# Performance work log

Measured on AMD Instinct MI355X. Metric: run time of the kernel, lower is better.

## Reference

```python
"""Two-layer interleaved hybrid decoder trunk with per-sequence adaLN conditioning.

Layer i uses token mixer (i mod 2): 0 = DSA-style sparse attention (lightning indexer,
top-k key selection, gathered GQA attention with QK-norm and rotary), 1 = LFM2-style
short gated convolution. Every token mixer is followed by a dense SwiGLU FFN. Every
sub-layer is pre-RMSNorm with adaLN shift/scale/gate computed from c.

Inputs:
  x          (BATCH, SEQ, D_MODEL) float32  residual stream
  c          (BATCH, D_MODEL)      float32  per-sequence conditioning vector
  positions  (BATCH, SEQ)          int32    absolute positions used by rotary
  parameters as built in setup_inputs()
Output:
  (BATCH, SEQ, D_MODEL) float32
"""
import math
import jax, jax.numpy as jnp
from jax import lax

D_MODEL = 1024
BATCH = 4
SEQ = 8192
DEPTH = 2

N_MIXERS = 2
N_HEADS = 16
HEAD_DIM = 64
N_KV_HEADS = 4
GROUP = N_HEADS // N_KV_HEADS
IDX_HEADS = 8
IDX_DIM = 64
TOPK_MAX = 256
Q_BLOCK = 128
ROPE_THETA = 10000.0
CONV_WIDTH = 3
FFN_HIDDEN = int(math.ceil(8 * D_MODEL / 3 / 256) * 256)
NORM_EPS = 1e-6
N_A = (DEPTH + 1) // 2
N_B = DEPTH // 2

Q_COLS = N_HEADS * HEAD_DIM
K_COLS = N_KV_HEADS * HEAD_DIM
V_COLS = N_KV_HEADS * HEAD_DIM
QI_COLS = IDX_HEADS * IDX_DIM
KI_COLS = IDX_DIM
WI_COLS = IDX_HEADS
ATTN_IN_COLS = Q_COLS + K_COLS + V_COLS + QI_COLS + KI_COLS + WI_COLS


def _rmsnorm(x, g):
    xf = x.astype(jnp.float32)
    y = xf * lax.rsqrt(jnp.mean(xf * xf, axis=-1, keepdims=True) + NORM_EPS)
    return (y * g.astype(jnp.float32)).astype(x.dtype)


def _layernorm(x, g, b):
    xf = x.astype(jnp.float32)
    mu = jnp.mean(xf, axis=-1, keepdims=True)
    var = jnp.mean(jnp.square(xf - mu), axis=-1, keepdims=True)
    y = (xf - mu) * lax.rsqrt(var + NORM_EPS)
    return (y * g.astype(jnp.float32) + b.astype(jnp.float32)).astype(x.dtype)


def _rope(x, pos):
    d = x.shape[-1]
    half = d // 2
    inv_freq = ROPE_THETA ** (-(jnp.arange(half, dtype=jnp.float32) * 2.0 / d))
    ang = pos.astype(jnp.float32)[..., None] * inv_freq
    cos = jnp.cos(ang)[:, :, None, :]
    sin = jnp.sin(ang)[:, :, None, :]
    xf = x.astype(jnp.float32)
    x1, x2 = xf[..., :half], xf[..., half:]
    out = jnp.concatenate([x1 * cos - x2 * sin, x2 * cos + x1 * sin], axis=-1)
    return out.astype(x.dtype)


def _dsa_mixer(h, positions, w_in, q_norm_g, k_norm_g, idx_k_ln_g, idx_k_ln_b, w_out):
    Bn, T, _ = h.shape
    proj = h @ w_in
    o0 = 0
    q = proj[..., o0:o0 + Q_COLS].reshape(Bn, T, N_HEADS, HEAD_DIM); o0 += Q_COLS
    k = proj[..., o0:o0 + K_COLS].reshape(Bn, T, N_KV_HEADS, HEAD_DIM); o0 += K_COLS
    v = proj[..., o0:o0 + V_COLS].reshape(Bn, T, N_KV_HEADS, HEAD_DIM); o0 += V_COLS
    qi = proj[..., o0:o0 + QI_COLS].reshape(Bn, T, IDX_HEADS, IDX_DIM); o0 += QI_COLS
    ki = proj[..., o0:o0 + KI_COLS]; o0 += KI_COLS
    wi = proj[..., o0:o0 + WI_COLS]

    q = _rope(_rmsnorm(q, q_norm_g), positions)
    k = _rope(_rmsnorm(k, k_norm_g), positions)
    qi = _rope(qi, positions)
    ki = _rope(_layernorm(ki, idx_k_ln_g, idx_k_ln_b)[:, :, None, :], positions)[:, :, 0, :]
    wi = wi * (IDX_HEADS ** -0.5 * IDX_DIM ** -0.5)

    topk = min(TOPK_MAX, T // 4)
    n_blk = T // Q_BLOCK
    key_idx = jnp.arange(T)
    scale = HEAD_DIM ** -0.5

    def to_blocks(a):
        return jnp.moveaxis(a.reshape(Bn, n_blk, Q_BLOCK, *a.shape[2:]), 1, 0)

    def block_fn(args):
        qb, qib, wib, start = args
        t_idx = start + jnp.arange(Q_BLOCK)
        s = jnp.einsum('bqhd,bsd->bqhs', qib, ki)
        score = jnp.einsum('bqhs,bqh->bqs', jax.nn.relu(s), wib).astype(jnp.float32)
        causal = key_idx[None, :] <= t_idx[:, None]
        score = jnp.where(causal[None], score, -jnp.inf)
        _, sel = lax.top_k(score, topk)
        sel_ok = sel <= t_idx[None, :, None]
        kg = jax.vmap(lambda a, i: a[i])(k, sel)
        vg = jax.vmap(lambda a, i: a[i])(v, sel)
        qg = qb.reshape(Bn, Q_BLOCK, N_KV_HEADS, GROUP, HEAD_DIM)
        logits = jnp.einsum('bqgrd,bqkgd->bqgrk', qg, kg).astype(jnp.float32) * scale
        logits = jnp.where(sel_ok[:, :, None, None, :], logits, -1e30)
        p = jax.nn.softmax(logits, axis=-1).astype(vg.dtype)
        o = jnp.einsum('bqgrk,bqkgd->bqgrd', p, vg)
        return o.reshape(Bn, Q_BLOCK, N_HEADS * HEAD_DIM)

    starts = jnp.arange(n_blk) * Q_BLOCK
    o = lax.map(block_fn, (to_blocks(q), to_blocks(qi), to_blocks(wi), starts))
    o = jnp.moveaxis(o, 0, 1).reshape(Bn, T, N_HEADS * HEAD_DIM)
    return o @ w_out


def _short_conv_mixer(h, w_in, conv_w, w_out):
    proj = h @ w_in
    b_gate, c_gate, u = jnp.split(proj, 3, axis=-1)
    z = c_gate * u
    z = lax.conv_general_dilated(
        z, conv_w[:, None, :].astype(z.dtype),
        window_strides=(1,), padding=[(CONV_WIDTH - 1, 0)],
        dimension_numbers=('NWC', 'WIO', 'NWC'),
        feature_group_count=z.shape[-1])
    return (b_gate * z) @ w_out


def _swiglu(h, w_gate, w_up, w_down):
    return (jax.nn.silu(h @ w_gate) * (h @ w_up)) @ w_down


def setup_inputs(seed: int = 0) -> dict:
    key = jax.random.key(seed)
    ks = jax.random.split(key, 20)
    D = D_MODEL

    def nrm(k, shape, s):
        return jax.random.normal(k, shape, dtype=jnp.float32) * s

    x = nrm(ks[0], (BATCH, SEQ, D), 1.0)
    c = nrm(ks[1], (BATCH, D), 1.0)
    positions = (jnp.arange(SEQ, dtype=jnp.int32)[None, :]
                 + jax.random.randint(ks[2], (BATCH, 1), 0, 1024, dtype=jnp.int32))
    ada_w = nrm(ks[3], (DEPTH, D, 6 * D), 0.5 * D ** -0.5)
    ada_b = nrm(ks[4], (DEPTH, 6 * D), 0.02)
    norm1_g = 1.0 + nrm(ks[5], (DEPTH, D), 0.02)
    norm2_g = 1.0 + nrm(ks[6], (DEPTH, D), 0.02)
    attn_w_in = nrm(ks[7], (N_A, D, ATTN_IN_COLS), D ** -0.5)
    attn_q_norm_g = 1.0 + nrm(ks[8], (N_A, HEAD_DIM), 0.02)
    attn_k_norm_g = 1.0 + nrm(ks[9], (N_A, HEAD_DIM), 0.02)
    idx_k_ln_g = 1.0 + nrm(ks[10], (N_A, IDX_DIM), 0.02)
    idx_k_ln_b = nrm(ks[11], (N_A, IDX_DIM), 0.02)
    attn_w_out = nrm(ks[12], (N_A, N_HEADS * HEAD_DIM, D), (N_HEADS * HEAD_DIM) ** -0.5)
    conv_w_in = nrm(ks[13], (N_B, D, 3 * D), D ** -0.5)
    conv_w = nrm(ks[14], (N_B, CONV_WIDTH, D), CONV_WIDTH ** -0.5)
    conv_w_out = nrm(ks[15], (N_B, D, D), D ** -0.5)
    ffn_w_gate = nrm(ks[16], (DEPTH, D, FFN_HIDDEN), D ** -0.5)
    ffn_w_up = nrm(ks[17], (DEPTH, D, FFN_HIDDEN), D ** -0.5)
    ffn_w_down = nrm(ks[18], (DEPTH, FFN_HIDDEN, D), FFN_HIDDEN ** -0.5)
    return {"x": x, "c": c, "positions": positions,
            "ada_w": ada_w, "ada_b": ada_b, "norm1_g": norm1_g, "norm2_g": norm2_g,
            "attn_w_in": attn_w_in, "attn_q_norm_g": attn_q_norm_g,
            "attn_k_norm_g": attn_k_norm_g, "idx_k_ln_g": idx_k_ln_g,
            "idx_k_ln_b": idx_k_ln_b, "attn_w_out": attn_w_out,
            "conv_w_in": conv_w_in, "conv_w": conv_w, "conv_w_out": conv_w_out,
            "ffn_w_gate": ffn_w_gate, "ffn_w_up": ffn_w_up, "ffn_w_down": ffn_w_down}


def reference(x, c, positions, ada_w, ada_b, norm1_g, norm2_g,
              attn_w_in, attn_q_norm_g, attn_k_norm_g, idx_k_ln_g, idx_k_ln_b, attn_w_out,
              conv_w_in, conv_w, conv_w_out, ffn_w_gate, ffn_w_up, ffn_w_down):
    c_act = jax.nn.silu(c)
    for i in range(DEPTH):
        mod = c_act @ ada_w[i] + ada_b[i]
        sh1, sc1, g1, sh2, sc2, g2 = [m[:, None, :] for m in jnp.split(mod, 6, axis=-1)]
        h = _rmsnorm(x, norm1_g[i]) * (1.0 + sc1) + sh1
        if i % N_MIXERS == 0:
            j = i // N_MIXERS
            y = _dsa_mixer(h, positions, attn_w_in[j], attn_q_norm_g[j], attn_k_norm_g[j],
                           idx_k_ln_g[j], idx_k_ln_b[j], attn_w_out[j])
        else:
            j = i // N_MIXERS
            y = _short_conv_mixer(h, conv_w_in[j], conv_w[j], conv_w_out[j])
        x = x + g1 * y
        h = _rmsnorm(x, norm2_g[i]) * (1.0 + sc2) + sh2
        x = x + g2 * _swiglu(h, ffn_w_gate[i], ffn_w_up[i], ffn_w_down[i])
    return x
```

## Files before the change

kernel.hip:

```cpp
#include <hip/hip_runtime.h>
#include <hip/hip_cooperative_groups.h>
#include <cstdio>
#include <cstdint>
#include <cmath>
namespace cg = cooperative_groups;
namespace pg8 {
#define PG8_LAS __attribute__((address_space(3)))
typedef unsigned short bf16_t;
typedef short bf16x8 __attribute__((ext_vector_type(8)));
typedef float f32x4 __attribute__((ext_vector_type(4)));
typedef unsigned u32x4 __attribute__((ext_vector_type(4)));
constexpr int BM = 256, BK = 64, HALF = 128, HTB = HALF * BK * 2  , STAGE_BYTES = 8 * HTB, NXCD = 8, WGM = 8;

__host__ __device__ __forceinline__ int lds_byte(int r, int c) { const int st = (r >> 4) * 2 + (c >> 5), rr = r & 15, cc = c & 31, ob = rr * 64 + cc * 2; return st * 1024 + (ob ^ (((ob >> 9) & 1) << 5)); }
__host__ __device__ __forceinline__ void stage_rc(int b, int& R, int& C) { const int st = b / 1024, sb = b % 1024, swz = sb ^ (((sb >> 9) & 1) << 5); R = (st >> 1) * 16 + swz / 64; C = (st & 1) * 32 + (swz % 64) / 2; }
__host__ __device__ __forceinline__ int perm32(int rho) { const int n = rho >> 4, i = rho & 15; return 8 * (i >> 2) + 4 * n + (i & 3); }

struct Unit { int pm, pn; };
struct Gemm { const bf16_t* A; const bf16_t* Bt; int M, N, K; };

struct StaticOrder {
    int nM, nN, nwg, G, c;
    __host__ __device__ void init(int M, int N, int G_, int c_) { nM = M / BM; nN = N / BM; nwg = nM * nN; G = G_; c = c_; }
    __host__ __device__ bool next(int i, Unit& u) const {
// ... 228 lines not shown
    const float* wg; const float* wu; const float* wd;
    float* out; unsigned char* ws;
    float inv_freq[32];
};

__device__ __forceinline__ float bf2f(unsigned v) { return __builtin_bit_cast(float, v << 16); }
__device__ __forceinline__ unsigned f2bf(float f) { unsigned u = __builtin_bit_cast(unsigned, f); return (u + 0x7fffu + ((u >> 16) & 1u)) >> 16; }
__device__ __forceinline__ unsigned pk2(float lo, float hi) { return pg8::cvt_pk_bf16(lo, hi); }
__device__ __forceinline__ float wave_sum(float v) {
#pragma unroll
    for (int o = 1; o < 64; o <<= 1) v += __shfl_xor(v, o);
    return v;
}

__device__ __forceinline__ void sincos_ang(float ang, float& s, float& c);
struct EpiAttnIn {
    static constexpr bool PERM = true, AFTER_DRAIN = false;
    bf16* O; int ldc; unsigned char* ws;
    __device__ __forceinline__ void operator()(const pg8::f32x4 (&acc)[2][2][4][2], const pg8::Unit& u, int wr, int wc, int fr, int fq) const {
        const int row0 = u.pm * 256 + wr * 64 + fr;
        bf16* Kb = (bf16*)(ws + WS_K); bf16* Vb = (bf16*)(ws + WS_V); bf16* KIb = (bf16*)(ws + WS_KI); float* WIb = (float*)(ws + WS_WI);
        const float* invf = (const float*)(ws + WS_INVF);
        if (u.pn == 5) {
#pragma unroll
            for (int ai = 0; ai < 2; ++ai)
#pragma unroll
                for (int m = 0; m < 4; ++m) { bf16* rowp = Vb + (size_t)(row0 + ai * 128 + m * 16) * 256 + wc * 64 + 8 * fq;
#pragma unroll
                    for (int bj = 0; bj < 2; ++bj) { const pg8::f32x4 v0 = acc[ai][bj][m][0], v1 = acc[ai][bj][m][1];
                        v4u w; w.x = pk2(v0[0], v0[1]); w.y = pk2(v0[2], v0[3]); w.z = pk2(v1[0], v1[1]); w.w = pk2(v1[2], v1[3]);
                        *(v4u*)(rowp + bj * 32) = w; } }
            return;
        }
        if (u.pn == 8 && wc >= 2) return;
        if (u.pn == 8 && wc == 1) {
            if (fq == 0) {
#pragma unroll
                for (int ai = 0; ai < 2; ++ai)
#pragma unroll
                    for (int m = 0; m < 4; ++m) { float* wp = WIb + (size_t)(row0 + ai * 128 + m * 16) * 8;
                        *(f32x4*)wp = acc[ai][0][m][0] * 0.04419417382415922f; *(f32x4*)(wp + 4) = acc[ai][0][m][1] * 0.04419417382415922f; }
            }
            return;
        }
        if (u.pn == 6 || u.pn == 7) {
            float fq8[8];
#pragma unroll
            for (int e = 0; e < 8; ++e) fq8[e] = invf[8 * fq + e];
            const int* posq = (const int*)((const unsigned long long*)(ws + WS_INVF + 256))[0];
#pragma unroll
            for (int ai = 0; ai < 2; ++ai)
#pragma unroll
                for (int m = 0; m < 4; ++m) { const int row = row0 + ai * 128 + m * 16; const float posf = (float)posq[row]; float ol[8], oh[8];
#pragma unroll
                    for (int e = 0; e < 8; ++e) { const float xl = bf2f(f2bf(acc[ai][0][m][e >> 2][e & 3])), xh = bf2f(f2bf(acc[ai][1][m][e >> 2][e & 3])); float sn, cs; sincos_ang(posf * fq8[e], sn, cs);
                        ol[e] = xl * cs - xh * sn; oh[e] = xh * cs + xl * sn; }
                    v4u wl, wh; wl.x = pk2(ol[0], ol[1]); wl.y = pk2(ol[2], ol[3]); wl.z = pk2(ol[4], ol[5]); wl.w = pk2(ol[6], ol[7]);
                    wh.x = pk2(oh[0], oh[1]); wh.y = pk2(oh[2], oh[3]); wh.z = pk2(oh[4], oh[5]); wh.w = pk2(oh[6], oh[7]);
                    bf16* qp = O + (size_t)row * ldc + u.pn * 256 + wc * 64 + 8 * fq; *(v4u*)qp = wl; *(v4u*)(qp + 32) = wh; }
            return;
        }
        const bool isk = (u.pn <= 4), isq = (u.pn < 4);
        const unsigned long long* ptab = (const unsigned long long*)(ws + WS_INVF + 256);
        const int* pos = (const int*)ptab[0]; const float* kg = (const float*)ptab[1]; const float* lng = (const float*)ptab[2]; const float* lnb = (const float*)ptab[3]; const float* qg = (const float*)ptab[4];
        float fr8[8];
#pragma unroll
        for (int e = 0; e < 8; ++e) fr8[e] = invf[8 * fq + e];
#pragma unroll
        for (int ai = 0; ai < 2; ++ai)
#pragma unroll
            for (int m = 0; m < 4; ++m) { const int row = row0 + ai * 128 + m * 16;
                float vl[8], vh[8];
#pragma unroll
                for (int e = 0; e < 8; ++e) { vl[e] = acc[ai][0][m][e >> 2][e & 3]; vh[e] = acc[ai][1][m][e >> 2][e & 3]; }
                float mu = 0.f;
                if (!isk) { float sm = 0.f;
#pragma unroll
                    for (int e = 0; e < 8; ++e) sm += vl[e] + vh[e];
                    sm += __shfl_xor(sm, 16); sm += __shfl_xor(sm, 32); mu = sm * (1.f / 64.f); }
                float ss = 0.f;
#pragma unroll
                for (int e = 0; e < 8; ++e) { vl[e] -= mu; vh[e] -= mu; ss += vl[e] * vl[e] + vh[e] * vh[e]; }
                ss += __shfl_xor(ss, 16); ss += __shfl_xor(ss, 32);
                const float rs = rsqrtf(ss * (1.f / 64.f) + EPS) * (isq ? 0.125f : 1.f), posf = (float)pos[row];
                float ol[8], oh[8];
                const float* lbp = lnb + 8 * fq; const float* gpp = (isq ? qg : (isk ? kg : lng)) + 8 * fq; asm volatile("" : "+v"(lbp), "+v"(gpp));
#pragma unroll
                for (int e = 0; e < 8; ++e) { const float yl = vl[e] * rs * gpp[e] + (isk ? 0.f : lbp[e]), yh = vh[e] * rs * gpp[32 + e] + (isk ? 0.f : lbp[32 + e]); float sn, cs; sincos_ang(posf * fr8[e], sn, cs);
                    ol[e] = yl * cs - yh * sn; oh[e] = yh * cs + yl * sn; }
                v4u wl, wh; wl.x = pk2(ol[0], ol[1]); wl.y = pk2(ol[2], ol[3]); wl.z = pk2(ol[4], ol[5]); wl.w = pk2(ol[6], ol[7]);
                wh.x = pk2(oh[0], oh[1]); wh.y = pk2(oh[2], oh[3]); wh.z = pk2(oh[4], oh[5]); wh.w = pk2(oh[6], oh[7]);
                if (isq) { bf16* qp = O + (size_t)row * ldc + u.pn * 256 + wc * 64 + 8 * fq; *(v4u*)qp = wl; *(v4u*)(qp + 32) = wh; }
                else if (isk) { bf16* kp = Kb + (size_t)row * 256 + wc * 64 + 8 * fq; *(v4u*)kp = wl; *(v4u*)(kp + 32) = wh; }
                else { const int sq = row & (T - 1);
                    bf16* kp = KIb + (size_t)(row - sq) * 64 + (sq >> 5) * 2048 + (sq & 31) * 8;
                    const int dl = 8 * fq, dh = 32 + 8 * fq;
                    *(v4u*)(kp + (dl >> 4) * 512 + ((dl >> 3) & 1) * 256) = wl; *(v4u*)(kp + (dh >> 4) * 512 + ((dh >> 3) & 1) * 256) = wh; }
            }
    }
};
struct EpiStore {
    static constexpr bool PERM = true, AFTER_DRAIN = false;
    bf16* O; int ldc;
    __device__ __forceinline__ void operator()(const pg8::f32x4 (&acc)[2][2][4][2], const pg8::Unit& u, int wr, int wc, int fr, int fq) const {
        const int row0 = u.pm * 256 + wr * 64 + fr, col0 = u.pn * 256 + wc * 32 + 8 * fq;
#pragma unroll
        for (int ai = 0; ai < 2; ++ai)
#pragma unroll
            for (int m = 0; m < 4; ++m) { bf16* rowp = O + (size_t)(row0 + ai * 128 + m * 16) * ldc + col0;
#pragma unroll
                for (int bj = 0; bj < 2; ++bj) { const pg8::f32x4 v0 = acc[ai][bj][m][0], v1 = acc[ai][bj][m][1];
                    v4u w; w.x = pk2(v0[0], v0[1]); w.y = pk2(v0[2], v0[3]); w.z = pk2(v1[0], v1[1]); w.w = pk2(v1[2], v1[3]);
                    *(v4u*)(rowp + bj * 128) = w; } }
    }
};
template <bool XIN_BF16, bool OUT_BF16> struct EpiResid {
    static constexpr bool PERM = true, AFTER_DRAIN = false;
    const void* xin; void* out; const float* gate;
    __device__ __forceinline__ void operator()(const pg8::f32x4 (&acc)[2][2][4][2], const pg8::Unit& u, int wr, int wc, int fr, int fq) const {
        const int row0 = u.pm * 256 + wr * 64 + fr, col0 = u.pn * 256 + wc * 32 + 8 * fq;
        const float* gp = gate + (size_t)((u.pm * 256) >> 13) * 6144 + col0;
        f32x4 gv[2][2];
#pragma unroll
        for (int bj = 0; bj < 2; ++bj)
#pragma unroll
            for (int n = 0; n < 2; ++n) gv[bj][n] = *(const f32x4*)(gp + bj * 128 + 4 * n);
#pragma unroll
        for (int ai = 0; ai < 2; ++ai)
#pragma unroll
            for (int m = 0; m < 4; ++m) { const size_t rb = (size_t)(row0 + ai * 128 + m * 16) * D + col0;
#pragma unroll
                for (int bj = 0; bj < 2; ++bj) { f32x4 x0, x1;
                    if (XIN_BF16) { const v4u w = *(const v4u*)((const bf16*)xin + rb + bj * 128);
                        x0 = (f32x4){bf2f(w.x & 0xffffu), bf2f(w.x >> 16), bf2f(w.y & 0xffffu), bf2f(w.y >> 16)}; x1 = (f32x4){bf2f(w.z & 0xffffu), bf2f(w.z >> 16), bf2f(w.w & 0xffffu), bf2f(w.w >> 16)}; }
                    else { x0 = *(const f32x4*)((const float*)xin + rb + bj * 128); x1 = *(const f32x4*)((const float*)xin + rb + bj * 128 + 4); }
                    const f32x4 o0 = x0 + gv[bj][0] * acc[ai][bj][m][0], o1 = x1 + gv[bj][1] * acc[ai][bj][m][1];
                    if (OUT_BF16) { v4u w; w.x = pk2(o0.x, o0.y); w.y = pk2(o0.z, o0.w); w.z = pk2(o1.x, o1.y); w.w = pk2(o1.z, o1.w); *(v4u*)((bf16*)out + rb + bj * 128) = w; }
                    else { *(f32x4*)((float*)out + rb + bj * 128) = o0; *(f32x4*)((float*)out + rb + bj * 128 + 4) = o1; } } }
    }
};
struct EpiConvIn {
    static constexpr bool PERM = true, AFTER_DRAIN = false;
    bf16* Z; bf16* Bg;
    __device__ __forceinline__ void operator()(const pg8::f32x4 (&acc)[2][2][4][2], const pg8::Unit& u, int wr, int wc, int fr, int fq) const {
        const int row0 = u.pm * 256 + wr * 64 + fr;
        if (u.pn < 8) {
            const int ch0 = u.pn * 128 + wc * 32 + 8 * fq;
#pragma unroll
            for (int ai = 0; ai < 2; ++ai)
#pragma unroll
                for (int m = 0; m < 4; ++m) { bf16* rowp = Z + (size_t)(row0 + ai * 128 + m * 16) * D + ch0;
                    const pg8::f32x4 z0 = acc[ai][0][m][0] * acc[ai][1][m][0], z1 = acc[ai][0][m][1] * acc[ai][1][m][1];
                    v4u w; w.x = pk2(z0[0], z0[1]); w.y = pk2(z0[2], z0[3]); w.z = pk2(z1[0], z1[1]); w.w = pk2(z1[2], z1[3]); *(v4u*)rowp = w; }
        } else {
            const int col0 = (u.pn - 8) * 256 + wc * 32 + 8 * fq;
#pragma unroll
            for (int ai = 0; ai < 2; ++ai)
#pragma unroll
                for (int m = 0; m < 4; ++m) { bf16* rowp = Bg + (size_t)(row0 + ai * 128 + m * 16) * D + col0;
#pragma unroll
                    for (int bj = 0; bj < 2; ++bj) { const pg8::f32x4 v0 = acc[ai][bj][m][0], v1 = acc[ai][bj][m][1];
                        v4u w; w.x = pk2(v0[0], v0[1]); w.y = pk2(v0[2], v0[3]); w.z = pk2(v1[0], v1[1]); w.w = pk2(v1[2], v1[3]);
                        *(v4u*)(rowp + bj * 128) = w; } }
        }
    }
};
struct EpiSwiglu {
// ... 304 lines not shown

typedef short v4i16_t __attribute__((ext_vector_type(4)));
__device__ __forceinline__ void gather_attn_phase(const Params& p, LAS unsigned char* lds, const bf16* PROJ, const bf16* Kb, const bf16* Vb, const unsigned short* SEL, bf16* Ob, int tid_in) {
    int tid = tid_in; asm volatile("" : "+v"(tid));
    const int lane = tid & 63, wave = __builtin_amdgcn_readfirstlane(tid >> 6);
    const int G = gridDim.x, ngroups = (G & 7) ? 1 : 8;
    const int x = blockIdx.x % ngroups, wix = (blockIdx.x / ngroups) * NWAVES + wave, nwx = (G / ngroups) * NWAVES;
    LAS unsigned char* img = lds + wave * 16384;
    LAS unsigned short* slb0 = (LAS unsigned short*)(lds + 131072 + wave * 1024); LAS unsigned short* slb1 = slb0 + 256;
    const int n16 = lane & 15, kg = lane >> 4, vrow = lane >> 3, vch = lane & 7;
    const int qq = (lane & 15) >> 2, pp = lane & 3;
    unsigned roff[4][2], kroff[2][2], klc[4], vlc[4];
#pragma unroll
    for (int i = 0; i < 4; ++i) { const int row = 8 * i + vrow; klc[i] = 16 * (vch ^ ((row ^ (row >> 3)) & 7)); vlc[i] = 16 * (2 * ((vch >> 1) ^ ((row >> 1) & 3)) + (vch & 1)); }
#pragma unroll
    for (int c = 0; c < 4; ++c)
#pragma unroll
        for (int tt = 0; tt < 2; ++tt) { const int row = 16 * tt + 4 * kg + qq; roff[c][tt] = 4096 + row * 128 + 32 * (c ^ ((row >> 1) & 3)) + 8 * pp; }
#pragma unroll
    for (int blk = 0; blk < 2; ++blk)
#pragma unroll
        for (int ks = 0; ks < 2; ++ks) { const int row = 16 * blk + n16; kroff[blk][ks] = row * 128 + 16 * ((kg + 4 * ks) ^ ((row ^ (row >> 3)) & 7)); }
    const int nq = (T - wix + nwx - 1) / nwx, npair = (16 - x + ngroups - 1) / ngroups, ntask = nq * npair;
    if (ntask <= 0) return;
#define TASK(i_, b_, g_, t_) const int pi_##b_ = x + ngroups * ((i_) / nq); const int b_ = pi_##b_ >> 2, g_ = pi_##b_ & 3, t_ = wix + nwx * ((i_) % nq);
#define SEL_LOAD(sv_, b_, t_) { v2u ld_ = *(const v2u*)(SEL + ((size_t)(b_) * T + (t_)) * 256 + 4 * lane); \
    v2u id_; id_.x = (unsigned)(4 * lane) | ((unsigned)(4 * lane + 1) << 16); id_.y = (unsigned)(4 * lane + 2) | ((unsigned)(4 * lane + 3) << 16); \
    sv_.x = (t_) >= 256 ? ld_.x : id_.x; sv_.y = (t_) >= 256 ? ld_.y : id_.y; }
#define Q_RAW(rq_, pos_, b_, g_, t_) { const size_t mq_ = (size_t)(b_) * T + (t_); const bf16* qp_ = PROJ + mq_ * NATTP + (4 * (g_) + (n16 & 3)) * 64 + 8 * kg; \
    rq_[0] = *(const v4u*)qp_; rq_[1] = *(const v4u*)(qp_ + 32); }
#define Q_FINISH(Bq_, rq_, pos_) { const v4u z_ = {0u, 0u, 0u, 0u}; (void)(pos_); Bq_[0] = __builtin_bit_cast(bf16x8, (n16 < 4) ? rq_[0] : z_); Bq_[1] = __builtin_bit_cast(bf16x8, (n16 < 4) ? rq_[1] : z_); }
#define SELX(S_, k_) ((int)((S_[(k_) >> 3][((k_) >> 1) & 3] >> (16 * ((k_) & 1))) & 0xffffu))
#define CH_DMA(buf, ch, S_, Kg_, Vg_) { \
    _Pragma("unroll") for (int i_ = 0; i_ < 4; ++i_) { const int sv2_ = SELX(S_, (ch) * 4 + i_); \
        __builtin_amdgcn_global_load_lds((const unsigned*)((Kg_) + (size_t)sv2_ * 512 + klc[i_]), (LAS unsigned*)(img + (buf) * 8192 + i_ * 1024), 16, 0, 0); \
        __builtin_amdgcn_global_load_lds((const unsigned*)((Vg_) + (size_t)sv2_ * 512 + vlc[i_]), (LAS unsigned*)(img + (buf) * 8192 + 4096 + i_ * 1024), 16, 0, 0); } }
#define SEL_REGS(S_, slp_) { _Pragma("unroll") for (int j_ = 0; j_ < 4; ++j_) S_[j_] = ((const LAS v4u*)((slp_) + vrow * 32))[j_]; }
    v4u selc[4], seln[4]; v4u rqn[2]; int posn = 0;
    float qgl[8], qgh[8], qinvf[8];
#pragma unroll
    for (int e = 0; e < 8; ++e) { qgl[e] = p.qg[8 * kg + e]; qgh[e] = p.qg[32 + 8 * kg + e]; qinvf[e] = p.inv_freq[8 * kg + e]; }
    bf16x8 Bq[2], Bqn[2]; v2u svn;
    {
        TASK(0, b0, g0, t0)
        SEL_LOAD(svn, b0, t0) *(LAS v2u*)(slb0 + 4 * lane) = svn;
        Q_RAW(rqn, posn, b0, g0, t0) Q_FINISH(Bq, rqn, posn)
        const char* Kg0 = (const char*)(Kb + (size_t)b0 * T * 256 + g0 * 64); const char* Vg0 = (const char*)(Vb + (size_t)b0 * T * 256 + g0 * 64);
        asm volatile("s_waitcnt lgkmcnt(0)" ::: "memory");
        SEL_REGS(selc, slb0)
        CH_DMA(0, 0, selc, Kg0, Vg0)
    }
    for (int i = 0; i < ntask; ++i) {
        LAS unsigned short* slc = (i & 1) ? slb1 : slb0; LAS unsigned short* sln = (i & 1) ? slb0 : slb1;
        TASK(i, b, g, t)
        const int inx = (i + 1 < ntask) ? i + 1 : i;
        TASK(inx, bn, gn, tn)
        const char* Kg = (const char*)(Kb + (size_t)b * T * 256 + g * 64); const char* Vg = (const char*)(Vb + (size_t)b * T * 256 + g * 64);
        const char* Kgn = (const char*)(Kb + (size_t)bn * T * 256 + gn * 64); const char* Vgn = (const char*)(Vb + (size_t)bn * T * 256 + gn * 64);
        const size_t m = (size_t)b * T + t;
        const int nsel = t < 255 ? t + 1 : 256;
        f32x4 Oacc[4];
#pragma unroll
        for (int c = 0; c < 4; ++c) Oacc[c] = (f32x4){0.f, 0.f, 0.f, 0.f};
        float lsum = 0.f;
#pragma unroll
        for (int ch = 0; ch < 8; ++ch) {
            if (ch == 0) { SEL_LOAD(svn, bn, tn) Q_RAW(rqn, posn, bn, gn, tn) }
            if (ch == 5) Q_FINISH(Bqn, rqn, posn)
            if (ch == 4) *(LAS v2u*)(sln + 4 * lane) = svn;
            if (ch == 6) { asm volatile("s_waitcnt lgkmcnt(0)" ::: "memory"); SEL_REGS(seln, sln) }
            if (ch < 7) CH_DMA((ch + 1) & 1, ch + 1, selc, Kg, Vg) else CH_DMA(0, 0, seln, Kgn, Vgn)
            asm volatile("s_waitcnt vmcnt(8)" ::: "memory");
            const int cb = ch & 1;
            LAS unsigned char* kst = img + cb * 8192; LAS unsigned char* vst = kst;
            const bf16x8 Ka0 = *(const LAS bf16x8*)(kst + kroff[0][0]), Ka1 = *(const LAS bf16x8*)(kst + kroff[0][1]), Ka2 = *(const LAS bf16x8*)(kst + kroff[1][0]), Ka3 = *(const LAS bf16x8*)(kst + kroff[1][1]);
            __builtin_amdgcn_sched_barrier(0);
            f32x4 S0 = {0.f, 0.f, 0.f, 0.f}, S1 = {0.f, 0.f, 0.f, 0.f};
            S0 = __builtin_amdgcn_mfma_f32_16x16x32_bf16(Ka0, Bq[0], S0, 0, 0, 0); S0 = __builtin_amdgcn_mfma_f32_16x16x32_bf16(Ka1, Bq[1], S0, 0, 0, 0);
            S1 = __builtin_amdgcn_mfma_f32_16x16x32_bf16(Ka2, Bq[0], S1, 0, 0, 0); S1 = __builtin_amdgcn_mfma_f32_16x16x32_bf16(Ka3, Bq[1], S1, 0, 0, 0);
            float p0[4], p1[4];
#pragma unroll
            for (int jj = 0; jj < 4; ++jj) { const int r0 = 4 * kg + jj, r1 = 16 + 4 * kg + jj;
                const int j0 = (r0 & 7) * 32 + ch * 4 + (r0 >> 3), j1 = (r1 & 7) * 32 + ch * 4 + (r1 >> 3);
                p0[jj] = (j0 < nsel) ? __expf(S0[jj]) : 0.f; p1[jj] = (j1 < nsel) ? __expf(S1[jj]) : 0.f; lsum += p0[jj] + p1[jj]; }
            v4u aw; aw.x = pk2(p0[0], p0[1]); aw.y = pk2(p0[2], p0[3]); aw.z = pk2(p1[0], p1[1]); aw.w = pk2(p1[2], p1[3]);
            const bf16x8 Ap = __builtin_bit_cast(bf16x8, aw);
            {
                v2u tr[4][2]; const unsigned vb = (unsigned)(__UINTPTR_TYPE__)vst;
                asm volatile("ds_read_b64_tr_b16 %0, %8\n\tds_read_b64_tr_b16 %1, %9\n\tds_read_b64_tr_b16 %2, %10\n\tds_read_b64_tr_b16 %3, %11\n\t"
                             "ds_read_b64_tr_b16 %4, %12\n\tds_read_b64_tr_b16 %5, %13\n\tds_read_b64_tr_b16 %6, %14\n\tds_read_b64_tr_b16 %7, %15\n\ts_waitcnt lgkmcnt(0)"
                             : "=&v"(tr[0][0]), "=&v"(tr[0][1]), "=&v"(tr[1][0]), "=&v"(tr[1][1]), "=&v"(tr[2][0]), "=&v"(tr[2][1]), "=&v"(tr[3][0]), "=&v"(tr[3][1])
                             : "v"(vb + roff[0][0]), "v"(vb + roff[0][1]), "v"(vb + roff[1][0]), "v"(vb + roff[1][1]), "v"(vb + roff[2][0]), "v"(vb + roff[2][1]), "v"(vb + roff[3][0]), "v"(vb + roff[3][1])
                             : "memory");
#pragma unroll
                for (int c = 0; c < 4; ++c) { v4u bw; bw.x = tr[c][0].x; bw.y = tr[c][0].y; bw.z = tr[c][1].x; bw.w = tr[c][1].y;
                    Oacc[c] = __builtin_amdgcn_mfma_f32_16x16x32_bf16(Ap, __builtin_bit_cast(bf16x8, bw), Oacc[c], 0, 0, 0); }
            }
        }
        Bq[0] = Bqn[0]; Bq[1] = Bqn[1];
#pragma unroll
        for (int j = 0; j < 4; ++j) selc[j] = seln[j];
        lsum += __shfl_xor(lsum, 16); lsum += __shfl_xor(lsum, 32);
        float linv[4];
#pragma unroll
        for (int j = 0; j < 4; ++j) linv[j] = 1.f / __shfl(lsum, j);
        if (lane < 16) {
#pragma unroll
            for (int c = 0; c < 4; ++c)
#pragma unroll
                for (int j = 0; j < 4; ++j) Ob[m * 1024 + (4 * g + j) * 64 + 16 * c + lane] = (bf16)f2bf(Oacc[c][j] * linv[j]);
        }
    }
#undef TASK
#undef SEL_LOAD
#undef Q_RAW
#undef Q_FINISH
#undef CH_LOAD
}

__device__ __forceinline__ float sum16(float v) { v += __shfl_xor(v, 1); v += __shfl_xor(v, 2); v += __shfl_xor(v, 4); v += __shfl_xor(v, 8); return v; }
__device__ __forceinline__ void rope_phase(const Params& p, const bf16* PROJ, bf16* Qb, bf16* Kb, bf16* Vb, bf16* QIb, bf16* KIb, float* WIb, int tid_in) {
    int tid = tid_in; asm volatile("" : "+v"(tid));
    const int lane = tid & 63, gw = blockIdx.x * NWAVES + __builtin_amdgcn_readfirstlane(tid >> 6), ngw = gridDim.x * NWAVES;
    const int hs = lane >> 4, d4 = lane & 15, d0 = 4 * d4;
    float invf[4], qgl[4], kgl[4], lg[4], lb[4];
#pragma unroll
    for (int e = 0; e < 4; ++e) { invf[e] = p.inv_freq[(d0 + e) & 31]; qgl[e] = p.qg[d0 + e]; kgl[e] = p.kg[d0 + e]; lg[e] = p.lng[d0 + e]; lb[e] = p.lnb[d0 + e]; }
    const float sg = (d4 < 8) ? -1.f : 1.f;
    for (int m = gw; m < M; m += ngw) {
        const float posf = (float)p.pos[m];
        float cs[4], sn[4];
#pragma unroll
        for (int e = 0; e < 4; ++e) { float s_, c_; sincos_ang(posf * invf[e], s_, c_); cs[e] = c_; sn[e] = s_ * sg; }
        const bf16* pr = PROJ + (size_t)m * NATTP;
#define LD4(v, ptr) { const v2u w_ = *(const v2u*)(ptr); v[0] = bf2f(w_.x & 0xffffu); v[1] = bf2f(w_.x >> 16); v[2] = bf2f(w_.y & 0xffffu); v[3] = bf2f(w_.y >> 16); }
#define ROPE_ST4(dst, y, scale) { float o_[4]; _Pragma("unroll") for (int e_ = 0; e_ < 4; ++e_) { const float pp_ = __shfl_xor(y[e_], 8); o_[e_] = (y[e_] * cs[e_] + pp_ * sn[e_]) * (scale); } \
    v2u w_; w_.x = pk2(o_[0], o_[1]); w_.y = pk2(o_[2], o_[3]); *(v2u*)(dst) = w_; }
        {
            float v[4]; LD4(v, pr + 1024 + hs * 64 + d0)
            const float ss = sum16((v[0] * v[0] + v[1] * v[1]) + (v[2] * v[2] + v[3] * v[3]));
            const float rs = rsqrtf(ss * (1.f / 64.f) + EPS);
            float y[4];
#pragma unroll
            for (int e = 0; e < 4; ++e) y[e] = v[e] * rs * kgl[e];
            ROPE_ST4(Kb + (size_t)m * 256 + hs * 64 + d0, y, 1.f)
            *(v2u*)(Vb + (size_t)m * 256 + hs * 64 + d0) = *(const v2u*)(pr + 1280 + hs * 64 + d0);
        }
        {
            float v[4]; LD4(v, pr + 2048 + d0)
            const float mu = sum16((v[0] + v[1]) + (v[2] + v[3])) * (1.f / 64.f);
            float dv[4];
#pragma unroll
            for (int e = 0; e < 4; ++e) dv[e] = v[e] - mu;
            const float var = sum16((dv[0] * dv[0] + dv[1] * dv[1]) + (dv[2] * dv[2] + dv[3] * dv[3])) * (1.f / 64.f);
            const float rs = rsqrtf(var + EPS);
            float y[4], o[4];
#pragma unroll
            for (int e = 0; e < 4; ++e) y[e] = dv[e] * rs * lg[e] + lb[e];
#pragma unroll
            for (int e = 0; e < 4; ++e) { const float pp = __shfl_xor(y[e], 8); o[e] = y[e] * cs[e] + pp * sn[e]; }
            const int sq = m & (T - 1);
            if (hs == 0) { v2u w; w.x = pk2(o[0], o[1]); w.y = pk2(o[2], o[3]);
                *(v2u*)(KIb + (size_t)(m - sq) * 64 + (sq >> 5) * 2048 + (d0 >> 4) * 512 + (((d0 >> 3) & 1) * 32 + (sq & 31)) * 8 + (d0 & 7)) = w; }
        }
        if (lane < 8) WIb[(size_t)m * 8 + lane] = bf2f(pr[2112 + lane]) * 0.04419417382415922f;
#undef LD4
#undef ROPE_ST4
    }
}

__device__ __forceinline__ void conv_phase(const float* cw, const bf16* Zb, bf16* Gb, int tid_in) {
    int tid = tid_in; asm volatile("" : "+v"(tid));
    const int lane = tid & 63, gw = blockIdx.x * NWAVES + __builtin_amdgcn_readfirstlane(tid >> 6), ngw = gridDim.x * NWAVES;
    const bf16* Bgp = Zb + (size_t)M * D;
    const int run = (M + ngw - 1) / ngw;
    const int m0 = gw * run, m1 = (m0 + run < M) ? m0 + run : M;
#define UNPK8(dst, w_) { dst[0] = bf2f(w_.x & 0xffffu); dst[1] = bf2f(w_.x >> 16); dst[2] = bf2f(w_.y & 0xffffu); dst[3] = bf2f(w_.y >> 16); dst[4] = bf2f(w_.z & 0xffffu); dst[5] = bf2f(w_.z >> 16); dst[6] = bf2f(w_.w & 0xffffu); dst[7] = bf2f(w_.w >> 16); }
#pragma unroll
    for (int jp = 0; jp < 2; ++jp) {
        if (m0 >= M) break;
        const int col = 8 * lane + 512 * jp;
        float w0[8], w1[8], w2[8];
        { const f32x4 a0 = *(const f32x4*)(cw + col), a1 = *(const f32x4*)(cw + col + 4), b0 = *(const f32x4*)(cw + 1024 + col), b1 = *(const f32x4*)(cw + 1024 + col + 4), c0 = *(const f32x4*)(cw + 2048 + col), c1 = *(const f32x4*)(cw + 2048 + col + 4);
#pragma unroll
          for (int e = 0; e < 4; ++e) { w0[e] = a0[e]; w0[4 + e] = a1[e]; w1[e] = b0[e]; w1[4 + e] = b1[e]; w2[e] = c0[e]; w2[4 + e] = c1[e]; } }
        float z1[8], z2[8];
        { const int t0 = m0 & (T - 1); const v4u zero = {0u, 0u, 0u, 0u};
          const v4u r1 = (t0 >= 1) ? *(const v4u*)(Zb + (size_t)(m0 - 1) * D + col) : zero, r2 = (t0 >= 2) ? *(const v4u*)(Zb + (size_t)(m0 - 2) * D + col) : zero;
          UNPK8(z1, r1) UNPK8(z2, r2) }
#pragma unroll 4
        for (int m = m0; m < m1; ++m) {
            if ((m & (T - 1)) == 0) {
#pragma unroll
                for (int e = 0; e < 8; ++e) { z1[e] = 0.f; z2[e] = 0.f; } }
            const v4u zr = *(const v4u*)(Zb + (size_t)m * D + col), bb = *(const v4u*)(Bgp + (size_t)m * D + col);
            float z0[8], bv[8], r[8]; UNPK8(z0, zr) UNPK8(bv, bb)
#pragma unroll
            for (int e = 0; e < 8; ++e) { r[e] = (w0[e] * z2[e] + w1[e] * z1[e] + w2[e] * z0[e]) * bv[e]; z2[e] = z1[e]; z1[e] = z0[e]; }
            v4u o; o.x = pk2(r[0], r[1]); o.y = pk2(r[2], r[3]); o.z = pk2(r[4], r[5]); o.w = pk2(r[6], r[7]);
            *(v4u*)(Gb + (size_t)m * D + col) = o;
        }
    }
#undef UNPK8
}


template <int l>
__device__ __forceinline__ void run_layer(const Params& p, LAS unsigned char* lds, const XcdBarrier& bar) {
    const int G = gridDim.x;
    unsigned char* ws = p.ws;
    bf16* Watt = (bf16*)(ws + WS_WATT); bf16* Wao = (bf16*)(ws + WS_WAO); bf16* Wci = (bf16*)(ws + WS_WCI); bf16* Wco = (bf16*)(ws + WS_WCO);
    float* modv = (float*)(ws + WS_MOD);
    bf16* H = (bf16*)(ws + WS_H); bf16* R1 = (bf16*)(ws + WS_R1);
    bf16* Qb = (bf16*)(ws + WS_Q); bf16* QIb = (bf16*)(ws + WS_QI); bf16* Kb = (bf16*)(ws + WS_K); bf16* Vb = (bf16*)(ws + WS_V); bf16* KIb = (bf16*)(ws + WS_KI);
    float* WIb = (float*)(ws + WS_WI); unsigned short* SELb = (unsigned short*)(ws + WS_SEL);
        const float* modl = modv + (size_t)l * 4 * 6144;
        bf16* XR = (bf16*)(ws + WS_XR);
        if (l == 0) norm_rows<false>(p.x, H, p.n1g, modl, 0, threadIdx.x); else norm_rows<true>(XR, H, p.n1g + 1024, modl, 0, threadIdx.x);
#ifdef PROBE_SYNC10
        for (int r_ = 0; r_ < 5; ++r_) xcd_barrier(bar);
#endif
        xcd_barrier(bar);
        { const int N = l == 0 ? NATTP : NCI;
          pg8::Gemm g{H, l == 0 ? Watt : Wci, M, N, 1024}; pg8::StaticOrder S; S.init(M, N, G, (int)blockIdx.x);
          if (l == 0) { EpiAttnIn E{R1, N, ws}; pg8::gemm_phase<EpiAttnIn, pg8::StaticOrder, true, true>(lds, g, S, E); }
          else { EpiConvIn E{R1, R1 + (size_t)M * D}; pg8::gemm_phase<EpiConvIn, pg8::StaticOrder, true, true>(lds, g, S, E); } }
        xcd_barrier(bar);
        if (l == 0) {
#ifndef NO_ATTN
            select_phase(p, lds, R1, KIb, WIb, SELb, threadIdx.x);
#ifdef PROBE_SEL2
            select_phase(p, lds, R1, KIb, WIb, SELb, threadIdx.x);
#endif
            xcd_barrier(bar);
            gather_attn_phase(p, lds, R1, Kb, Vb, SELb, Qb  , threadIdx.x);
#else
            for (size_t i = (size_t)blockIdx.x * NTHR + tid; i < (size_t)M * D / 8; i += (size_t)G * NTHR) ((v4u*)R1)[i] = (v4u){0u, 0u, 0u, 0u};
#endif
        } else {
            conv_phase(p.conv_w, R1, Qb  , threadIdx.x);
#ifdef PROBE_MISC2
            conv_phase(p.conv_w, R1, Qb, threadIdx.x);
#endif
        }
        xcd_barrier(bar);
        { pg8::Gemm g{Qb, l == 0 ? Wao : Wco, M, 1024, 1024}; pg8::StaticOrder S; S.init(M, 1024, G, (int)blockIdx.x);
          if (l == 0) { EpiResid<false, true> E{p.x, XR, modl + 2 * 1024}; pg8::gemm_phase<EpiResid<false, true>, pg8::StaticOrder, true, true>(lds, g, S, E); }
          else { EpiResid<true, true> E{XR, XR, modl + 2 * 1024}; pg8::gemm_phase<EpiResid<true, true>, pg8::StaticOrder, true, true>(lds, g, S, E); } }
        xcd_barrier(bar);
        norm_rows<true>(XR, H, p.n2g + l * 1024, modl, 3, threadIdx.x);
        xcd_barrier(bar);
        { pg8::Gemm g{H, (const bf16*)(ws + (l ? WS_WGU1 : WS_WGU0)), M, NGU, 1024}; pg8::StaticOrder S; S.init(M, NGU, G, (int)blockIdx.x);
          EpiSwiglu E{R1};
          pg8::gemm_phase<EpiSwiglu, pg8::StaticOrder, true, true>(lds, g, S, E);
#ifdef PROBE_GU2
          if (l == 0) pg8::gemm_phase<EpiSwiglu, pg8::StaticOrder, true, true>(lds, g, S, E);
#endif
          }
        xcd_barrier(bar);
        { pg8::Gemm g{R1, (const bf16*)(ws + (l ? WS_WD1 : WS_WD0)), M, 1024, FF}; pg8::StaticOrder S; S.init(M, 1024, G, (int)blockIdx.x);
          if (l == 0) { EpiResid<true, true> E{XR, XR, modl + 5 * 1024}; pg8::gemm_phase<EpiResid<true, true>, pg8::StaticOrder, true, true>(lds, g, S, E); }
          else { EpiResid<true, false> E{XR, p.out, modl + 5 * 1024}; pg8::gemm_phase<EpiResid<true, false>, pg8::StaticOrder, true, true>(lds, g, S, E); } }
        if (l == 0) xcd_barrier(bar);
}

__global__ void __launch_bounds__(NTHR, 2) fwd_kernel(Params p) {
    extern __shared__ __attribute__((aligned(16))) unsigned char lds_raw[];
    cg::grid_group grid = cg::this_grid();
    LAS unsigned char* lds = (LAS unsigned char*)lds_raw;
    const int tid = threadIdx.x, lane = tid & 63, wave = __builtin_amdgcn_readfirstlane(tid >> 6);
    const int G = gridDim.x, gw = blockIdx.x * NWAVES + wave, ngw = G * NWAVES;
    unsigned char* ws = p.ws;
    bf16* Watt = (bf16*)(ws + WS_WATT); bf16* Wao = (bf16*)(ws + WS_WAO); bf16* Wci = (bf16*)(ws + WS_WCI); bf16* Wco = (bf16*)(ws + WS_WCO);
    float* modv = (float*)(ws + WS_MOD);
    bf16* H = (bf16*)(ws + WS_H); bf16* R1 = (bf16*)(ws + WS_R1);
    bf16* Qb = (bf16*)(ws + WS_Q); bf16* QIb = (bf16*)(ws + WS_QI); bf16* Kb = (bf16*)(ws + WS_K); bf16* Vb = (bf16*)(ws + WS_V); bf16* KIb = (bf16*)(ws + WS_KI);
    float* WIb = (float*)(ws + WS_WI);

    if (tid < 4) ((LAS unsigned*)(lds + LDS_BARST))[tid] = 0u;
    __syncthreads();
    const XcdBarrier bar = xcd_barrier_post((unsigned*)(ws + WS_BAR), (volatile LAS unsigned*)(lds + LDS_BARST));
    if (blockIdx.x == 0 && tid < 32) ((float*)(ws + WS_INVF))[tid] = p.inv_freq[tid];
    if (blockIdx.x == 0 && tid == 32) { unsigned long long* pt = (unsigned long long*)(ws + WS_INVF + 256);
        pt[0] = (unsigned long long)p.pos; pt[1] = (unsigned long long)p.kg; pt[2] = (unsigned long long)p.lng; pt[3] = (unsigned long long)p.lnb; pt[4] = (unsigned long long)p.qg; }
#ifdef PROBE_P02
    for (int rep_ = 0; rep_ < 2; ++rep_) {
// ... 72 lines not shown
```

Measured before the change: 2.625 ms.

## Fold log2e into Q scale to use exp2, and restructure conv phase row-strided

```diff
diff --git a/kernel.hip b/kernel.hip
--- a/kernel.hip
+++ b/kernel.hip
@@ -334,7 +334,7 @@
 #pragma unroll
                 for (int e = 0; e < 8; ++e) { vl[e] -= mu; vh[e] -= mu; ss += vl[e] * vl[e] + vh[e] * vh[e]; }
                 ss += __shfl_xor(ss, 16); ss += __shfl_xor(ss, 32);
-                const float rs = rsqrtf(ss * (1.f / 64.f) + EPS) * (isq ? 0.125f : 1.f), posf = (float)pos[row];
+                const float rs = rsqrtf(ss * (1.f / 64.f) + EPS) * (isq ? 0.125f * 1.4426950408889634f : 1.f)    , posf = (float)pos[row];
                 float ol[8], oh[8];
                 const float* lbp = lnb + 8 * fq; const float* gpp = (isq ? qg : (isk ? kg : lng)) + 8 * fq; asm volatile("" : "+v"(lbp), "+v"(gpp));
 #pragma unroll
@@ -805,7 +805,7 @@
 #pragma unroll
             for (int jj = 0; jj < 4; ++jj) { const int r0 = 4 * kg + jj, r1 = 16 + 4 * kg + jj;
                 const int j0 = (r0 & 7) * 32 + ch * 4 + (r0 >> 3), j1 = (r1 & 7) * 32 + ch * 4 + (r1 >> 3);
-                p0[jj] = (j0 < nsel) ? __expf(S0[jj]) : 0.f; p1[jj] = (j1 < nsel) ? __expf(S1[jj]) : 0.f; lsum += p0[jj] + p1[jj]; }
+                p0[jj] = (j0 < nsel) ? __builtin_amdgcn_exp2f(S0[jj]) : 0.f; p1[jj] = (j1 < nsel) ? __builtin_amdgcn_exp2f(S1[jj]) : 0.f; lsum += p0[jj] + p1[jj]; }
             v4u aw; aw.x = pk2(p0[0], p0[1]); aw.y = pk2(p0[2], p0[3]); aw.z = pk2(p1[0], p1[1]); aw.w = pk2(p1[2], p1[3]);
             const bf16x8 Ap = __builtin_bit_cast(bf16x8, aw);
             {
@@ -896,35 +896,30 @@
     int tid = tid_in; asm volatile("" : "+v"(tid));
     const int lane = tid & 63, gw = blockIdx.x * NWAVES + __builtin_amdgcn_readfirstlane(tid >> 6), ngw = gridDim.x * NWAVES;
     const bf16* Bgp = Zb + (size_t)M * D;
-    const int run = (M + ngw - 1) / ngw;
-    const int m0 = gw * run, m1 = (m0 + run < M) ? m0 + run : M;
-#define UNPK8(dst, w_) { dst[0] = bf2f(w_.x & 0xffffu); dst[1] = bf2f(w_.x >> 16); dst[2] = bf2f(w_.y & 0xffffu); dst[3] = bf2f(w_.y >> 16); dst[4] = bf2f(w_.z & 0xffffu); dst[5] = bf2f(w_.z >> 16); dst[6] = bf2f(w_.w & 0xffffu); dst[7] = bf2f(w_.w >> 16); }
-#pragma unroll
-    for (int jp = 0; jp < 2; ++jp) {
-        if (m0 >= M) break;
-        const int col = 8 * lane + 512 * jp;
-        float w0[8], w1[8], w2[8];
-        { const f32x4 a0 = *(const f32x4*)(cw + col), a1 = *(const f32x4*)(cw + col + 4), b0 = *(const f32x4*)(cw + 1024 + col), b1 = *(const f32x4*)(cw + 1024 + col + 4), c0 = *(const f32x4*)(cw + 2048 + col), c1 = *(const f32x4*)(cw + 2048 + col + 4);
-#pragma unroll
-          for (int e = 0; e < 4; ++e) { w0[e] = a0[e]; w0[4 + e] = a1[e]; w1[e] = b0[e]; w1[4 + e] = b1[e]; w2[e] = c0[e]; w2[4 + e] = c1[e]; } }
-        float z1[8], z2[8];
-        { const int t0 = m0 & (T - 1); const v4u zero = {0u, 0u, 0u, 0u};
-          const v4u r1 = (t0 >= 1) ? *(const v4u*)(Zb + (size_t)(m0 - 1) * D + col) : zero, r2 = (t0 >= 2) ? *(const v4u*)(Zb + (size_t)(m0 - 2) * D + col) : zero;
-          UNPK8(z1, r1) UNPK8(z2, r2) }
-#pragma unroll 4
-        for (int m = m0; m < m1; ++m) {
-            if ((m & (T - 1)) == 0) {
-#pragma unroll
-                for (int e = 0; e < 8; ++e) { z1[e] = 0.f; z2[e] = 0.f; } }
-            const v4u zr = *(const v4u*)(Zb + (size_t)m * D + col), bb = *(const v4u*)(Bgp + (size_t)m * D + col);
-            float z0[8], bv[8], r[8]; UNPK8(z0, zr) UNPK8(bv, bb)
-#pragma unroll
-            for (int e = 0; e < 8; ++e) { r[e] = (w0[e] * z2[e] + w1[e] * z1[e] + w2[e] * z0[e]) * bv[e]; z2[e] = z1[e]; z1[e] = z0[e]; }
-            v4u o; o.x = pk2(r[0], r[1]); o.y = pk2(r[2], r[3]); o.z = pk2(r[4], r[5]); o.w = pk2(r[6], r[7]);
+    for (int m = gw; m < M; m += ngw) {
+        const int t = m & (T - 1);
+#pragma unroll
+        for (int jp = 0; jp < 2; ++jp) {
+            const int col = 8 * lane + 512 * jp;
+            float accv[8];
+#pragma unroll
+            for (int e = 0; e < 8; ++e) accv[e] = 0.f;
+#pragma unroll
+            for (int w = 0; w < 3; ++w) {
+                const int dt = 2 - w;
+                const bool ok = t - dt >= 0; const float wz = ok ? 1.f : 0.f;
+                const v4u zz = *(const v4u*)(Zb + (size_t)(ok ? m - dt : m) * D + col);
+                const f32x4 w0 = *(const f32x4*)(cw + w * 1024 + col) * wz, w1 = *(const f32x4*)(cw + w * 1024 + col + 4) * wz;
+                accv[0] += w0.x * bf2f(zz.x & 0xffffu); accv[1] += w0.y * bf2f(zz.x >> 16); accv[2] += w0.z * bf2f(zz.y & 0xffffu); accv[3] += w0.w * bf2f(zz.y >> 16);
+                accv[4] += w1.x * bf2f(zz.z & 0xffffu); accv[5] += w1.y * bf2f(zz.z >> 16); accv[6] += w1.z * bf2f(zz.w & 0xffffu); accv[7] += w1.w * bf2f(zz.w >> 16);
+            }
+            const v4u bb = *(const v4u*)(Bgp + (size_t)m * D + col);
+            v4u o;
+            o.x = pk2(accv[0] * bf2f(bb.x & 0xffffu), accv[1] * bf2f(bb.x >> 16)); o.y = pk2(accv[2] * bf2f(bb.y & 0xffffu), accv[3] * bf2f(bb.y >> 16));
+            o.z = pk2(accv[4] * bf2f(bb.z & 0xffffu), accv[5] * bf2f(bb.z >> 16)); o.w = pk2(accv[6] * bf2f(bb.w & 0xffffu), accv[7] * bf2f(bb.w >> 16));
             *(v4u*)(Gb + (size_t)m * D + col) = o;
         }
     }
-#undef UNPK8
 }
 
 
```

Measured after the change: 2.615 ms. About the same (-0.4%).
